# Optimization experiments

Measured on AMD Instinct MI355X. Metric: run time of the kernel, lower is better.

## Reference

```python
import math
import jax
import jax.numpy as jnp
from jax import lax
import numpy as np

D_MODEL = 1024
BATCH = 8
SEQ = 4096
DEPTH = 2
DEC_BATCH = 8
DEC_SEQ = 2048

GRID_W = 64
BLOCK = 128
HEAD_DIM = 64
MIX_WIDTH = D_MODEL
EPS = 1e-6
ROPE_THETA = 10000.0

A_HEADS = 4
A_KV = 2
WINDOW = 128
B_HEADS = 4
B_Q_RANK = 256
B_KV_RANK = 128
B_NOPE = 64
B_ROPE = 32
B_V = 64
C_HEADS = 4
C_KV = 2
D_HEADS = 4
D_QK = 32
D_V = 64

N_ALIBI = A_HEADS + D_HEADS

D_FF = 2816
CONV_W = 3

IN_SIZES = (
    A_HEADS * HEAD_DIM, A_KV * HEAD_DIM, A_KV * HEAD_DIM,
    B_Q_RANK, B_KV_RANK, B_ROPE,
    C_HEADS * HEAD_DIM, C_KV * HEAD_DIM, C_KV * HEAD_DIM,
    D_HEADS * 2 * D_QK, D_HEADS * 2 * D_QK, D_HEADS * D_V,
)
IN_WIDTH = sum(IN_SIZES)


def rms_norm(x, g):
    xf = x.astype(jnp.float32)
    y = xf * lax.rsqrt(jnp.mean(xf * xf, axis=-1, keepdims=True) + EPS)
    return (y * g.astype(jnp.float32)).astype(x.dtype)


def rope(x, pos):
    dim = x.shape[-1]
    half = dim // 2
    inv = ROPE_THETA ** (-jnp.arange(half, dtype=jnp.float32) * 2.0 / dim)
    ang = pos[:, None] * inv[None, :]
    cos = jnp.cos(ang)[:, None, :]
    sin = jnp.sin(ang)[:, None, :]
    xf = x.astype(jnp.float32)
    x1, x2 = xf[..., :half], xf[..., half:]
    return jnp.concatenate([x1 * cos - x2 * sin, x2 * cos + x1 * sin], axis=-1).astype(x.dtype)


def sweep_query_blocks(fn, qs):
    bsz, s_len = qs[0].shape[:2]
    nb = s_len // BLOCK
    blocks = tuple(jnp.swapaxes(a.reshape(bsz, nb, BLOCK, *a.shape[2:]), 0, 1) for a in qs)
    out = lax.map(fn, (jnp.arange(nb), *blocks))
    out = jnp.swapaxes(out, 0, 1)
    return out.reshape(bsz, s_len, *out.shape[3:])


def windowed_sink_attention(q, k, v, sink, slopes):
    bsz, s_len = q.shape[:2]
    nb = s_len // BLOCK
    grp = A_HEADS // A_KV
    qb = q.reshape(bsz, nb, BLOCK, A_KV, grp, HEAD_DIM)

    def band(t):
        tp = jnp.pad(t, ((0, 0), (BLOCK, BLOCK), (0, 0), (0, 0))).reshape(bsz, nb + 2, BLOCK, A_KV, HEAD_DIM)
        return jnp.concatenate([tp[:, :-2], tp[:, 1:-1], tp[:, 2:]], axis=2)

    kb, vb = band(k), band(v)
    s = jnp.einsum("bnqkgd,bnjkd->bnkgqj", qb, kb, preferred_element_type=jnp.float32) * (HEAD_DIM ** -0.5)
    blk = jnp.arange(nb)
    qpos = blk[:, None] * BLOCK + jnp.arange(BLOCK)[None, :]
    kpos = (blk[:, None] - 1) * BLOCK + jnp.arange(3 * BLOCK)[None, :]
    dist = jnp.abs(qpos[:, :, None] - kpos[:, None, :])
    valid = (dist <= WINDOW) & (kpos >= 0)[:, None, :] & (kpos < s_len)[:, None, :]
    m_h = slopes.reshape(A_KV, grp)[None, None, :, :, None, None]
    s = s - m_h * dist.astype(jnp.float32)[None, :, None, None]
    s = jnp.where(valid[None, :, None, None], s, -jnp.inf)
    sink_l = sink.astype(jnp.float32).reshape(A_KV, grp)[None, None, :, :, None, None]
    m = jnp.maximum(jnp.max(s, axis=-1, keepdims=True), sink_l)
    p = jnp.exp(s - m)
    p = p / (jnp.sum(p, axis=-1, keepdims=True) + jnp.exp(sink_l - m))
    o = jnp.einsum("bnkgqj,bnjkd->bnqkgd", p.astype(v.dtype), vb)
    return o.reshape(bsz, s_len, A_HEADS * HEAD_DIM)


def latent_attention(c_q, c_kv, k_rope_raw, q_norm, w_q_up, kv_norm, w_kv_up, pos):
    bsz, s_len = c_q.shape[:2]
    q = (rms_norm(c_q, q_norm) @ w_q_up).reshape(bsz, s_len, B_HEADS, B_NOPE + B_ROPE)
    q_nope = q[..., :B_NOPE]
    q_rope = rope(q[..., B_NOPE:], pos)
    kv = (rms_norm(c_kv, kv_norm) @ w_kv_up).reshape(bsz, s_len, B_HEADS, B_NOPE + B_V)
    k_nope, vh = kv[..., :B_NOPE], kv[..., B_NOPE:]
    k_rope = rope(k_rope_raw[:, :, None, :], pos)[:, :, 0]
    scale = (B_NOPE + B_ROPE) ** -0.5

    def block(args):
        _, qn, qr = args
        s = (jnp.einsum("bqhd,bshd->bhqs", qn, k_nope, preferred_element_type=jnp.float32)
             + jnp.einsum("bqhd,bsd->bhqs", qr, k_rope, preferred_element_type=jnp.float32)) * scale
        p = jax.nn.softmax(s, axis=-1).astype(vh.dtype)
        return jnp.einsum("bhqs,bshd->bqhd", p, vh)

    o = sweep_query_blocks(block, (q_nope, q_rope))
    return o.reshape(bsz, s_len, B_HEADS * B_V)


def axial_rope_gqa(q, k, v, q_norm, k_norm, row_pos, col_pos):
    bsz, s_len = q.shape[:2]
    grp = C_HEADS // C_KV
    half = HEAD_DIM // 2

    def prep(t, n_h, g):
        t = rms_norm(t.reshape(bsz, s_len, n_h, HEAD_DIM), g)
        return jnp.concatenate([rope(t[..., :half], row_pos), rope(t[..., half:], col_pos)], axis=-1)

    qh = prep(q, C_HEADS, q_norm).reshape(bsz, s_len, C_KV, grp, HEAD_DIM)
    kh = prep(k, C_KV, k_norm)
    vh = v.reshape(bsz, s_len, C_KV, HEAD_DIM)
    scale = HEAD_DIM ** -0.5

    def block(args):
        _, qb = args
        s = jnp.einsum("bqkgd,bskd->bkgqs", qb, kh, preferred_element_type=jnp.float32) * scale
        p = jax.nn.softmax(s, axis=-1).astype(vh.dtype)
        return jnp.einsum("bkgqs,bskd->bqkgd", p, vh)

    o = sweep_query_blocks(block, (qh,))
    return o.reshape(bsz, s_len, C_HEADS * HEAD_DIM)


def differential_attention(q, k, v, lq1, lk1, lq2, lk2, sub_norm, slopes, lam_init):
    bsz, s_len = q.shape[:2]
    f32 = jnp.float32
    qh = q.reshape(bsz, s_len, D_HEADS, 2, D_QK)
    kh = k.reshape(bsz, s_len, D_HEADS, 2, D_QK)
    vh = v.reshape(bsz, s_len, D_HEADS, D_V)
    lam = (jnp.exp(jnp.sum(lq1.astype(f32) * lk1.astype(f32)))
           - jnp.exp(jnp.sum(lq2.astype(f32) * lk2.astype(f32))) + lam_init)
    kpos = jnp.arange(s_len)
    scale = D_QK ** -0.5

    def block(args):
        i, qb = args
        s = jnp.einsum("bqhcd,bshcd->bhcqs", qb, kh, preferred_element_type=f32) * scale
        qpos = i * BLOCK + jnp.arange(BLOCK)
        dist = jnp.abs(qpos[:, None] - kpos[None, :]).astype(f32)
        s = s - slopes[None, :, None, None, None] * dist
        p = jax.nn.softmax(s, axis=-1)
        a = p[:, :, 0] - lam * p[:, :, 1]
        return jnp.einsum("bhqs,bshd->bqhd", a.astype(vh.dtype), vh)

    o = sweep_query_blocks(block, (qh,))
    o = rms_norm(o, sub_norm) * (1.0 - lam_init)
    return o.reshape(bsz, s_len, D_HEADS * D_V)


def conv_gated_mlp(x, w_up, b_up, conv_w, conv_b, w_down):
    h = x @ w_up + b_up
    hp = jnp.pad(h, ((0, 0), (CONV_W // 2, CONV_W // 2), (0, 0)))
    h = conv_w[0] * hp[:, :-2] + conv_w[1] * hp[:, 1:-1] + conv_w[2] * hp[:, 2:] + conv_b
    a, b = jnp.split(h, 2, axis=-1)
    return (jax.nn.silu(a) * b) @ w_down


def trunk(x, g_attn, w_in, a_sink, b_q_norm, b_w_q_up, b_kv_norm, b_w_kv_up, c_q_norm, c_k_norm,
          d_lambda_q1, d_lambda_k1, d_lambda_q2, d_lambda_k2, d_sub_norm, w_out,
          g_ffn, w_up, b_up, conv_w, conv_b, w_down, g_final):
    bsz, s_len, _ = x.shape
    f32 = jnp.float32
    pos = jnp.arange(s_len, dtype=f32)
    rows = s_len // GRID_W
    row_pos = jnp.broadcast_to(jnp.arange(rows, dtype=f32)[:, None], (rows, GRID_W)).reshape(s_len)
    col_pos = jnp.broadcast_to(jnp.arange(GRID_W, dtype=f32)[None, :], (rows, GRID_W)).reshape(s_len)
    slopes = 2.0 ** (-8.0 * (jnp.arange(N_ALIBI, dtype=f32) + 1.0) / N_ALIBI)
    split_at = np.cumsum(IN_SIZES)[:-1].tolist()
    for l in range(DEPTH):
        h = rms_norm(x, g_attn[l]) @ w_in[l]
        aq, ak, av, bcq, bckv, bkr, cq, ck, cv, dq, dk, dv = jnp.split(h, split_at, axis=-1)
        o_a = windowed_sink_attention(
            aq.reshape(bsz, s_len, A_HEADS, HEAD_DIM),
            ak.reshape(bsz, s_len, A_KV, HEAD_DIM),
            av.reshape(bsz, s_len, A_KV, HEAD_DIM),
            a_sink[l], slopes[:A_HEADS])
        o_b = latent_attention(bcq, bckv, bkr, b_q_norm[l], b_w_q_up[l], b_kv_norm[l], b_w_kv_up[l], pos)
        o_c = axial_rope_gqa(cq, ck, cv, c_q_norm[l], c_k_norm[l], row_pos, col_pos)
        lam_init = 0.8 - 0.6 * math.exp(-0.3 * l)
        o_d = differential_attention(dq, dk, dv, d_lambda_q1[l], d_lambda_k1[l], d_lambda_q2[l], d_lambda_k2[l],
                                     d_sub_norm[l], slopes[A_HEADS:], lam_init)
        x = x + jnp.concatenate([o_a, o_b, o_c, o_d], axis=-1) @ w_out[l]
        x = x + conv_gated_mlp(rms_norm(x, g_ffn[l]), w_up[l], b_up[l], conv_w[l], conv_b[l], w_down[l])
    return rms_norm(x, g_final)


def setup_inputs(seed: int = 0) -> dict:
    key = jax.random.key(seed)
    ks = jax.random.split(key, 24)
    f32 = jnp.float32
    L = DEPTH

    def nrm(k, shape, scale):
        return jax.random.normal(k, shape, f32) * scale

    def gain(k, shape):
        return 1.0 + 0.05 * jax.random.normal(k, shape, f32)

    return {
        "x_prompt": nrm(ks[0], (BATCH, SEQ, D_MODEL), 1.0),
        "x_sample": nrm(ks[1], (DEC_BATCH, DEC_SEQ, D_MODEL), 1.0),
        "g_attn": gain(ks[2], (L, D_MODEL)),
        "w_in": nrm(ks[3], (L, D_MODEL, IN_WIDTH), D_MODEL ** -0.5),
        "a_sink": nrm(ks[4], (L, A_HEADS), 0.5),
        "b_q_norm": gain(ks[5], (L, B_Q_RANK)),
        "b_w_q_up": nrm(ks[6], (L, B_Q_RANK, B_HEADS * (B_NOPE + B_ROPE)), B_Q_RANK ** -0.5),
        "b_kv_norm": gain(ks[7], (L, B_KV_RANK)),
        "b_w_kv_up": nrm(ks[8], (L, B_KV_RANK, B_HEADS * (B_NOPE + B_V)), B_KV_RANK ** -0.5),
        "c_q_norm": gain(ks[9], (L, HEAD_DIM)),
# ... rest of the reference not shown
```

## Files before the change

### kernel.hip

```cpp
#include <hip/hip_runtime.h>
#include <hip/hip_cooperative_groups.h>
#include <cstdio>
#include <cstdint>
namespace cg = cooperative_groups;

#ifndef SUBMASK
#define SUBMASK 0xffff
#endif
#ifndef SUB2B
#define SUB2B 7
#endif
#ifndef ATMODE
#define ATMODE 15
#endif
#ifndef PROBE_ATTN
#define PROBE_ATTN 1
#endif
#ifndef PROBE_GEMM
#define PROBE_GEMM 1
#endif
#ifndef PROBE_P0
#define PROBE_P0 1
#endif
#ifndef PROBE_BAR
// ... 142 lines not shown
            PG8_WAIT_V(8); PG8_WAIT_L(0); PG8_BAR; PG8_MMA(0, 0, At, B0); PG8_MMA(0, 1, At, B1); PG8_BAR; PG8_SCHED;
            PG8_LDA(At, 1, 1); PG8_STAGE(PG8_SB(1, 0), b3, voffB); PG8_STAGE(PG8_SB(1, 1), b3 + hstepB, voffB); PG8_STAGE(PG8_SA(1, 0), a3, voffA);
            PG8_WAIT_V(8); PG8_WAIT_L(0); PG8_BAR; PG8_MMA(1, 0, At, B0); PG8_MMA(1, 1, At, B1); PG8_BAR; PG8_SCHED;
            } else {
            PG8_LDB(B0, 0, 0); PG8_SCHED; PG8_LDA(At, 0, 0); PG8_STAGE(PG8_SA(1, 1), a1 + hstepA, voffA);
            PG8_WAIT_L(8); PG8_BAR; PG8_WAIT_L(0); PG8_MMA(0, 0, At, B0); PG8_BAR; PG8_SCHED;
            PG8_LDB(B1, 0, 1); PG8_STAGE(PG8_SB(0, 0), b2, voffB);
            PG8_BAR; PG8_WAIT_L(0); PG8_MMA(0, 1, At, B1); PG8_BAR;
            PG8_LDA(At, 0, 1); PG8_STAGE(PG8_SA(0, 0), a2, voffA);
            PG8_BAR; PG8_WAIT_L(0); PG8_MMA(1, 0, At, B0); PG8_BAR; PG8_SCHED;
            PG8_STAGE(PG8_SB(0, 1), b2 + hstepB, voffB);
            PG8_WAIT_V(6); PG8_BAR; PG8_MMA(1, 1, At, B1); PG8_BAR;
            PG8_LDB(B0, 1, 0); PG8_SCHED; PG8_LDA(At, 1, 0); PG8_STAGE(PG8_SA(0, 1), a2 + hstepA, voffA);
            PG8_WAIT_L(8); PG8_BAR; PG8_WAIT_L(0); PG8_MMA(0, 0, At, B0); PG8_BAR; PG8_SCHED;
            PG8_LDB(B1, 1, 1); PG8_STAGE(PG8_SB(1, 0), b3, voffB);
            PG8_BAR; PG8_WAIT_L(0); PG8_MMA(0, 1, At, B1); PG8_BAR;
            PG8_LDA(At, 1, 1); PG8_STAGE(PG8_SA(1, 0), a3, voffA);
            PG8_BAR; PG8_WAIT_L(0); PG8_MMA(1, 0, At, B0); PG8_BAR; PG8_SCHED;
            PG8_STAGE(PG8_SB(1, 1), b3 + hstepB, voffB);
            PG8_WAIT_V(6); PG8_BAR; PG8_MMA(1, 1, At, B1); PG8_BAR;
            }
        }
        if constexpr (ALIGN_EPI) { if (wr == 0) PG8_BAR; }
        E(acc, cur, wr, wc);
        if (!has_next) break;
#pragma unroll
        for (int a = 0; a < 2; ++a)
#pragma unroll
            for (int b = 0; b < 2; ++b)
#pragma unroll
                for (int m = 0; m < 4; ++m)
#pragma unroll
                    for (int n = 0; n < 2; ++n) acc[a][b][m][n] = (f32x4){0.f, 0.f, 0.f, 0.f};
        cur = nxt; cA = nA; cB = nB; ++ui;
        if constexpr (ALIGN_EPI) { if (wr == 1) PG8_BAR; }
    }
    PG8_WAIT_V(0);
    if constexpr (!ALIGN_EPI) { if (wr == 0) PG8_BAR; }
    PG8_BAR;
#undef PG8_SA
#undef PG8_SB
#undef PG8_STAGE
#undef PG8_LDA
#undef PG8_LDB
#undef PG8_MMA
#undef PG8_WAIT_V
#undef PG8_WAIT_L
#undef PG8_BAR
#undef PG8_SCHED
}
}

struct Order {
    int nM, nN, nwg, G, c;
    DI void init(int nM_, int nN_) { nM = nM_; nN = nN_; nwg = nM * nN; G = gridDim.x; c = blockIdx.x; }
    DI bool next(int i, int& pm, int& pn) const {
        const long L = (long)i * G + c; if (L >= nwg) return false;
        int wgid = (int)L; { const int q = nwg / 8, r = nwg % 8, xcd = wgid % 8, off = wgid / 8; wgid = (xcd < r ? xcd * (q + 1) : r * (q + 1) + (xcd - r) * q) + off; }
        const int nig = 8 * nN, gid = wgid / nig, fm = gid * 8, gsz = (nM - fm) < 8 ? (nM - fm) : 8;
        pm = fm + ((wgid % nig) % gsz); pn = (wgid % nig) / gsz; return true;
    }
};
struct SchedStd {
    Order o; const char* A; const char* B; long astride, bstride;
    DI bool next(int i, pg8::Unit& u) const { int pm, pn; if (!o.next(i, pm, pn)) return false; u.pm = pm; u.pn = pn; u.A = A + pm * astride; u.B = B + pn * bstride; return true; }
};
struct SchedInproj {
    Order o; const char* XB; const char* W;
    DI bool next(int i, pg8::Unit& u) const { int pm, pn; if (!o.next(i, pm, pn)) return false; u.pm = pm; u.pn = pn;
        const char* xt = XB + (long)pm * 256 * DMODEL * 2;
        if (pn < 7) { u.A = xt; u.B = W + (long)pn * 256 * DMODEL * 2; } else { u.A = W + (long)(1792 + 256 * (pn - 7)) * DMODEL * 2; u.B = xt; }
        return true; }
};
template <int MODE>
struct EpiScaleStore {
    bf16_t* O; int ldo; const float* rsum; float invn; int ncols; float* sq0; float* sq1;
    DI void operator()(f32x4 (&acc)[2][2][4][2], const pg8::Unit& u, int wr, int wc) const { (*this)(acc, 256 * u.pm, 256 * u.pn, wr, wc); }
    DI void operator()(f32x4 (&acc)[2][2][4][2], int row0, int col0, int wr, int wc) const {
        const int lane_ = lane_id(), fr = lane_ & 15, fq = lane_ >> 4;
        float cs[2][8];
        if (MODE == 1) {
#pragma unroll
            for (int bj = 0; bj < 2; ++bj)
#pragma unroll
                for (int j = 0; j < 8; ++j) cs[bj][j] = rsqrtf(gptr(rsum)[(unsigned)(col0 + 128 * bj + 32 * wc + 8 * fq + j)] * invn + EPS);
        }
#pragma unroll
        for (int ai = 0; ai < 2; ++ai)
#pragma unroll
            for (int m = 0; m < 4; ++m) {
                const int row = row0 + 128 * ai + 64 * wr + 16 * m + fr;
                float rs = 1.f, ssq = 0.f;
                if (MODE == 0) rs = rsqrtf(gptr(rsum)[(unsigned)row] * invn + EPS);
#pragma unroll
                for (int bj = 0; bj < 2; ++bj) {
                    const int col = col0 + 128 * bj + 32 * wc + 8 * fq;
                    if (col >= ncols) continue;
                    f32x4 v0 = acc[ai][bj][m][0], v1 = acc[ai][bj][m][1];
                    if (MODE == 0) { v0 = v0 * rs; v1 = v1 * rs; }
                    else { v0 = v0 * (f32x4){cs[bj][0], cs[bj][1], cs[bj][2], cs[bj][3]}; v1 = v1 * (f32x4){cs[bj][4], cs[bj][5], cs[bj][6], cs[bj][7]}; }
                    u32x4 w; w.x = pk2(v0[0], v0[1]); w.y = pk2(v0[2], v0[3]); w.z = pk2(v1[0], v1[1]); w.w = pk2(v1[2], v1[3]);
                    *(GAS u32x4*)(gptr(O) + (unsigned)(row * ldo + col)) = w;
                    if (MODE == 0 && sq0 && (col0 == 512 || (col0 == 768 && bj == 0)))
                        ssq += (v0[0] * v0[0] + v0[1] * v0[1]) + (v0[2] * v0[2] + v0[3] * v0[3]) + (v1[0] * v1[0] + v1[1] * v1[1]) + (v1[2] * v1[2] + v1[3] * v1[3]);
                }
                if (MODE == 0 && sq0 && (col0 == 512 || col0 == 768)) {
                    ssq += __shfl_xor(ssq, 16); ssq += __shfl_xor(ssq, 32);
                    if (fq == 0 && (col0 == 512 || wc < 4)) atomicAdd((col0 == 512 ? sq0 : sq1) + row, ssq);
                }
                asm volatile("" ::: "memory");
            }
    }
};
// ... 399 lines not shown
#pragma unroll
    for (int r = 1; r < 16; ++r) mx = fmaxf(mx, s[0][r]);
#pragma unroll
    for (int r = 0; r < 16; ++r) mx = fmaxf(mx, s[1][r]);
    mx = fmaxf(mx, __shfl_xor(mx, 32));
    if (first || __any(mx > 8.f)) {
        const float dl = first ? mx : fmaxf(mx, 0.f);
        mhat += dl;
#pragma unroll
        for (int blk = 0; blk < 2; ++blk)
#pragma unroll
            for (int r = 0; r < 16; ++r) s[blk][r] -= dl;
        const float f = first ? 1.f : __builtin_amdgcn_exp2f(-dl);
        l *= f;
#pragma unroll
        for (int d = 0; d < 2; ++d)
#pragma unroll
            for (int r = 0; r < 16; ++r) o[d][r] *= f;
    }
    float ps = 0.f;
#pragma unroll
    for (int blk = 0; blk < 2; ++blk)
#pragma unroll
        for (int r = 0; r < 16; ++r) { const float p = __builtin_amdgcn_exp2f(s[blk][r]); s[blk][r] = p; ps += p; }
    l += ps;
    bf16x8 pf[2][2];
#pragma unroll
    for (int blk = 0; blk < 2; ++blk)
#pragma unroll
        for (int kk = 0; kk < 2; ++kk) {
            u32x4 pw; pw.x = pk2(s[blk][8 * kk + 0], s[blk][8 * kk + 1]); pw.y = pk2(s[blk][8 * kk + 2], s[blk][8 * kk + 3]);
            pw.z = pk2(s[blk][8 * kk + 4], s[blk][8 * kk + 5]); pw.w = pk2(s[blk][8 * kk + 6], s[blk][8 * kk + 7]);
            pf[blk][kk] = __builtin_bit_cast(bf16x8, pw);
        }
    bf16x8 vA[2][2], vB[2][2];
#pragma unroll
    for (int kk = 0; kk < 2; ++kk)
#pragma unroll
        for (int d = 0; d < 2; ++d) vA[d][kk] = *(const LAS bf16x8*)(vbuf + ((32 * d + r32) * AT_VLD + 16 * kk + 8 * hi) * 2);
#pragma unroll
    for (int kk = 0; kk < 2; ++kk)
#pragma unroll
        for (int d = 0; d < 2; ++d) vB[d][kk] = *(const LAS bf16x8*)(vbuf + ((32 * d + r32) * AT_VLD + 32 + 16 * kk + 8 * hi) * 2);
#pragma unroll
    for (int kk = 0; kk < 2; ++kk)
#pragma unroll
        for (int d = 0; d < 2; ++d) o[d] = __builtin_amdgcn_mfma_f32_32x32x16_bf16(vA[d][kk], pf[0][kk], o[d], 0, 0, 0);
#pragma unroll
    for (int kk = 0; kk < 2; ++kk)
#pragma unroll
        for (int d = 0; d < 2; ++d) o[d] = __builtin_amdgcn_mfma_f32_32x32x16_bf16(vB[d][kk], pf[1][kk], o[d], 0, 0, 0);
}

DI void attn_d_post(f32x16 (&s)[2], float& mhat, float& l, f32x16 (&o)[2], bf16x8 (&pf)[2][2], const bool diag, const float adj, const float adj32, const float dq, const float slope2, const bool first) {
    if (!diag) {
        const float sref0 = mhat - adj, sref1 = sref0 - adj32;
#pragma unroll
        for (int r = 0; r < 16; ++r) { s[0][r] -= sref0; s[1][r] -= sref1; }
    } else {
#pragma unroll
        for (int blk = 0; blk < 2; ++blk)
#pragma unroll
            for (int r = 0; r < 16; ++r) s[blk][r] = s[blk][r] - slope2 * fabsf(dq - (float)(32 * blk + (r & 3) + 8 * (r >> 2))) - mhat;
    }
    float mx = s[0][0];
#pragma unroll
    for (int r = 1; r < 16; ++r) mx = fmaxf(mx, s[0][r]);
#pragma unroll
    for (int r = 0; r < 16; ++r) mx = fmaxf(mx, s[1][r]);
    mx = fmaxf(mx, __shfl_xor(mx, 32));
    if (first || __any(mx > 8.f)) {
        const float dl = first ? mx : fmaxf(mx, 0.f);
        mhat += dl;
#pragma unroll
        for (int blk = 0; blk < 2; ++blk)
#pragma unroll
            for (int r = 0; r < 16; ++r) s[blk][r] -= dl;
        const float f = first ? 1.f : __builtin_amdgcn_exp2f(-dl);
        l *= f;
#pragma unroll
        for (int d = 0; d < 2; ++d)
#pragma unroll
            for (int r = 0; r < 16; ++r) o[d][r] *= f;
    }
    float ps = 0.f;
#pragma unroll
    for (int blk = 0; blk < 2; ++blk)
#pragma unroll
        for (int r = 0; r < 16; ++r) { const float p = __builtin_amdgcn_exp2f(s[blk][r]); s[blk][r] = p; ps += p; }
    l += ps;
#pragma unroll
    for (int blk = 0; blk < 2; ++blk)
#pragma unroll
        for (int kk = 0; kk < 2; ++kk) {
            u32x4 pw; pw.x = pk2(s[blk][8 * kk + 0], s[blk][8 * kk + 1]); pw.y = pk2(s[blk][8 * kk + 2], s[blk][8 * kk + 3]);
            pw.z = pk2(s[blk][8 * kk + 4], s[blk][8 * kk + 5]); pw.w = pk2(s[blk][8 * kk + 6], s[blk][8 * kk + 7]);
            pf[blk][kk] = __builtin_bit_cast(bf16x8, pw);
        }
}
DI void attn_tile_d2(const bf16x8* qf, const LAS unsigned char* kb, const LAS unsigned char* vbuf, float& m0, float& l0, f32x16 (&o0)[2], float& m1, float& l1, f32x16 (&o1)[2],
                     const f32x16& pat, const bool diag, const float adj, const float adj32, float dq, float slope2, int r32, int hi, const bool first) {
    f32x16 s0[2], s1[2];
    {
        bf16x8 kf[2][4];
#pragma unroll
        for (int d0 = 0; d0 < 4; ++d0)
#pragma unroll
            for (int blk = 0; blk < 2; ++blk) kf[blk][d0] = *(const LAS bf16x8*)(kb + ((32 * blk + r32) * AT_KLD + 16 * d0 + 8 * hi) * 2);
        if (!diag) {
#pragma unroll
            for (int d0 = 0; d0 < 2; ++d0)
#pragma unroll
                for (int blk = 0; blk < 2; ++blk) {
                    s0[blk] = __builtin_amdgcn_mfma_f32_32x32x16_bf16(kf[blk][d0], qf[d0], d0 == 0 ? pat : s0[blk], 0, 0, 0);
                    s1[blk] = __builtin_amdgcn_mfma_f32_32x32x16_bf16(kf[blk][2 + d0], qf[2 + d0], d0 == 0 ? pat : s1[blk], 0, 0, 0);
                }
        } else {
            const f32x16 zero16 = {0.f, 0.f, 0.f, 0.f, 0.f, 0.f, 0.f, 0.f, 0.f, 0.f, 0.f, 0.f, 0.f, 0.f, 0.f, 0.f};
#pragma unroll
            for (int d0 = 0; d0 < 2; ++d0)
#pragma unroll
                for (int blk = 0; blk < 2; ++blk) {
                    s0[blk] = __builtin_amdgcn_mfma_f32_32x32x16_bf16(kf[blk][d0], qf[d0], d0 == 0 ? zero16 : s0[blk], 0, 0, 0);
                    s1[blk] = __builtin_amdgcn_mfma_f32_32x32x16_bf16(kf[blk][2 + d0], qf[2 + d0], d0 == 0 ? zero16 : s1[blk], 0, 0, 0);
                }
        }
    }
    bf16x8 pf0[2][2], pf1[2][2];
    attn_d_post(s0, m0, l0, o0, pf0, diag, adj, adj32, dq, slope2, first);
    float dq1 = dq; asm volatile("" : "+v"(dq1));
    attn_d_post(s1, m1, l1, o1, pf1, diag, adj, adj32, dq1, slope2, first);
#pragma unroll
    for (int blk = 0; blk < 2; ++blk) {
        bf16x8 vf[2][2];
#pragma unroll
        for (int kk = 0; kk < 2; ++kk)
#pragma unroll
            for (int d = 0; d < 2; ++d) vf[kk][d] = *(const LAS bf16x8*)(vbuf + ((32 * d + r32) * AT_VLD + 32 * blk + 16 * kk + 8 * hi) * 2);
#pragma unroll
        for (int kk = 0; kk < 2; ++kk)
#pragma unroll
            for (int d = 0; d < 2; ++d) {
                o0[d] = __builtin_amdgcn_mfma_f32_32x32x16_bf16(vf[kk][d], pf0[blk][kk], o0[d], 0, 0, 0);
                o1[d] = __builtin_amdgcn_mfma_f32_32x32x16_bf16(vf[kk][d], pf1[blk][kk], o1[d], 0, 0, 0);
            }
    }
}

DI void attn_d2_x(const bf16x8* qf, const LAS unsigned char* kb, f32x16 (&s1)[2], bf16x8 (&pf0)[2][2], float& m0, float& l0, f32x16 (&o0)[2],
                  const f32x16& pat, const bool diag, const float adj, const float adj32, float dq, float slope2, int r32, int hi, const bool first) {
    f32x16 s0[2];
    {
        bf16x8 kf[2][4];
#pragma unroll
        for (int d0 = 0; d0 < 4; ++d0)
#pragma unroll
            for (int blk = 0; blk < 2; ++blk) kf[blk][d0] = *(const LAS bf16x8*)(kb + ((32 * blk + r32) * AT_KLD + 16 * d0 + 8 * hi) * 2);
        if (!diag) {
#pragma unroll
            for (int d0 = 0; d0 < 2; ++d0)
#pragma unroll
                for (int blk = 0; blk < 2; ++blk) {
                    s0[blk] = __builtin_amdgcn_mfma_f32_32x32x16_bf16(kf[blk][d0], qf[d0], d0 == 0 ? pat : s0[blk], 0, 0, 0);
                    s1[blk] = __builtin_amdgcn_mfma_f32_32x32x16_bf16(kf[blk][2 + d0], qf[2 + d0], d0 == 0 ? pat : s1[blk], 0, 0, 0);
                }
        } else {
            const f32x16 zero16 = {0.f, 0.f, 0.f, 0.f, 0.f, 0.f, 0.f, 0.f, 0.f, 0.f, 0.f, 0.f, 0.f, 0.f, 0.f, 0.f};
#pragma unroll
            for (int d0 = 0; d0 < 2; ++d0)
#pragma unroll
                for (int blk = 0; blk < 2; ++blk) {
                    s0[blk] = __builtin_amdgcn_mfma_f32_32x32x16_bf16(kf[blk][d0], qf[d0], d0 == 0 ? zero16 : s0[blk], 0, 0, 0);
                    s1[blk] = __builtin_amdgcn_mfma_f32_32x32x16_bf16(kf[blk][2 + d0], qf[2 + d0], d0 == 0 ? zero16 : s1[blk], 0, 0, 0);
                }
        }
    }
    attn_d_post(s0, m0, l0, o0, pf0, diag, adj, adj32, dq, slope2, first);
}
DI void attn_d2_y(const LAS unsigned char* vbuf, f32x16 (&s1)[2], const bf16x8 (&pf0)[2][2], float& m1, float& l1, f32x16 (&o1)[2], f32x16 (&o0)[2],
                  const bool diag, const float adj, const float adj32, float dq, float slope2, int r32, int hi, const bool first) {
    bf16x8 pf1[2][2];
    attn_d_post(s1, m1, l1, o1, pf1, diag, adj, adj32, dq, slope2, first);
#pragma unroll
    for (int blk = 0; blk < 2; ++blk) {
        bf16x8 vf[2][2];
#pragma unroll
        for (int kk = 0; kk < 2; ++kk)
#pragma unroll
            for (int d = 0; d < 2; ++d) vf[kk][d] = *(const LAS bf16x8*)(vbuf + ((32 * d + r32) * AT_VLD + 32 * blk + 16 * kk + 8 * hi) * 2);
#pragma unroll
        for (int kk = 0; kk < 2; ++kk)
#pragma unroll
            for (int d = 0; d < 2; ++d) {
                o0[d] = __builtin_amdgcn_mfma_f32_32x32x16_bf16(vf[kk][d], pf0[blk][kk], o0[d], 0, 0, 0);
                o1[d] = __builtin_amdgcn_mfma_f32_32x32x16_bf16(vf[kk][d], pf1[blk][kk], o1[d], 0, 0, 0);
            }
    }
}

template <int MODE>
DI void attn_unit(const AttnArgs& a, unsigned char* smem_, int tid) {
    LAS unsigned char* smem = (LAS unsigned char*)smem_;
    constexpr int NQF = (MODE == 1) ? 6 : 4;
    constexpr bool DIST2 = false;
    const int lane = tid & 63, w = __builtin_amdgcn_readfirstlane(tid >> 6), r32 = lane & 31, hi = lane >> 5;
    constexpr bool SPLIT = (MODE == 3);
    const int grp = w >> 2;
    const int qw = a.q0 + 32 * w;
    const long qrow = a.row0 + qw + r32;
    bf16x8 qf[NQF];
#pragma unroll
    for (int d0 = 0; d0 < NQF; ++d0) qf[d0] = *(const GAS bf16x8*)(gptr(a.Q) + qrow * a.ldq + 16 * d0 + 8 * hi);
    int tb = 0, te = a.S / 64;
    if (MODE == 0) { const int lo = a.q0 - 128, hi_ = a.q0 + 384; tb = (lo < 0 ? 0 : lo) / 64; te = (hi_ > a.S ? a.S : hi_) / 64; }
    const int kkey = tid >> 3, kch = tid & 7;
    const GAS bf16_t* kp = gptr(a.K) + (a.row0 + kkey) * (long)a.ldk + kch * 8;
    const GAS bf16_t* k2p = gptr(a.K2) + (a.row0 + (tid >> 2)) * (long)a.ldk2 + (tid & 3) * 8;
    const GAS bf16_t* vp = gptr(a.VT) + (long)(tid >> 3) * MTOK + a.row0 + (tid & 7) * 8;
    const int kdst = (kkey * AT_KLD + kch * 8) * 2, k2dst = ((tid >> 2) * AT_KLD + 64 + (tid & 3) * 8) * 2, vdst = ((tid >> 3) * AT_VLD + 16 * ((tid & 7) >> 1) + 4 * (tid & 1)) * 2;
    u32x4 kr, k2r, vr;
    kr = *(const GAS u32x4*)(kp + (long)tb * 64 * a.ldk);
    if (MODE == 1 && tid < 256) k2r = *(const GAS u32x4*)(k2p + (long)tb * 64 * a.ldk2);
    vr = *(const GAS u32x4*)(vp + tb * 64);
    *(LAS u32x4*)(smem + kdst) = kr;
    if (MODE == 1 && tid < 256) *(LAS u32x4*)(smem + k2dst) = k2r;
    *(LAS u32x2*)(smem + AT_VOFF + vdst) = (u32x2){vr.x, vr.y}; *(LAS u32x2*)(smem + AT_VOFF + vdst + 16) = (u32x2){vr.z, vr.w};
    if (DIST2 && tb + 1 < te) {
        kr = *(const GAS u32x4*)(kp + (long)(tb + 1) * 64 * a.ldk);
        if (MODE == 1 && tid < 256) k2r = *(const GAS u32x4*)(k2p + (long)(tb + 1) * 64 * a.ldk2);
        vr = *(const GAS u32x4*)(vp + (tb + 1) * 64);
    }
    __syncthreads();
    float m0 = 0.f, l0 = 0.f, m1 = 0.f, l1 = 0.f;
    if (MODE == 0) { m0 = a.sink2; l0 = hi == 0 ? 1.f : 0.f; }
    f32x16 o0[2], o1[2], ng0, ng1, pat;
#pragma unroll
    for (int r = 0; r < 16; ++r) { ng0[r] = -m0; ng1[r] = 0.f; }
    bool flipped = false;
    if (MODE == 3) {
#pragma unroll
        for (int r = 0; r < 16; ++r) pat[r] = a.slope2 * (float)((r & 3) + 8 * (r >> 2));
    }
#pragma unroll
    for (int d = 0; d < 2; ++d)
#pragma unroll
        for (int r = 0; r < 16; ++r) { o0[d][r] = 0.f; o1[d][r] = 0.f; }
    auto step = [&](const int t, u32x4& xk, u32x4& xk2, u32x4& xv, u32x4& yk, u32x4& yk2, u32x4& yv) __attribute__((always_inline)) {
        const int cur = (t - tb) & 1;
        const bool more = (t + 1 < te);
        const bool more2 = (t + 2 < te);
        if (DIST2 ? more2 : more) {
            const int tl = t + (DIST2 ? 2 : 1);
            yk = *(const GAS u32x4*)(kp + (long)tl * 64 * a.ldk);
            if (MODE == 1 && tid < 256) yk2 = *(const GAS u32x4*)(k2p + (long)tl * 64 * a.ldk2);
            yv = *(const GAS u32x4*)(vp + tl * 64);
        }
        const LAS unsigned char* kb = smem + cur * AT_KBUF;
        const LAS unsigned char* vb = smem + AT_VOFF + cur * AT_VBUF;
        const int k0 = t * 64;
        bool active = true;
        if (MODE == 0) active = (k0 + 63 >= qw - 128) && (k0 <= qw + 31 + 128);
        if (SPLIT && MODE == 3) {
            f32x16 s1d[2]; bf16x8 pf0d[2][2];
            const float dq = (float)(qw + r32 - k0 - 4 * hi);
            const bool first = (t == tb);
            const bool right = (k0 > qw + 31), diag = !right && !(k0 + 63 < qw);
            if (right && !flipped) {
#pragma unroll
                for (int r = 0; r < 16; ++r) { pat[r] = -pat[r]; asm volatile("" : "+v"(pat[r])); }
                flipped = true;
            }
            const float adj = right ? a.slope2 * dq : -a.slope2 * dq;
            const float adj32 = right ? -32.f * a.slope2 : 32.f * a.slope2;
            attn_d2_x(qf, kb, s1d, pf0d, m0, l0, o0, pat, diag, adj, adj32, dq, a.slope2, r32, hi, first);
            if (grp == 1 && more) {
                LAS unsigned char* nb = smem + (cur ^ 1) * AT_KBUF;
                *(LAS u32x4*)(nb + kdst) = xk;
                *(LAS u32x2*)(smem + AT_VOFF + (cur ^ 1) * AT_VBUF + vdst) = (u32x2){xv.x, xv.y}; *(LAS u32x2*)(smem + AT_VOFF + (cur ^ 1) * AT_VBUF + vdst + 16) = (u32x2){xv.z, xv.w};
            }
            asm volatile("s_waitcnt lgkmcnt(0)" ::: "memory"); __builtin_amdgcn_s_barrier(); asm volatile("" ::: "memory");
            float dq1 = dq; asm volatile("" : "+v"(dq1));
            attn_d2_y(vb, s1d, pf0d, m1, l1, o1, o0, diag, adj, adj32, dq1, a.slope2, r32, hi, first);
            if (grp == 0 && more) {
                LAS unsigned char* nb = smem + (cur ^ 1) * AT_KBUF;
                *(LAS u32x4*)(nb + kdst) = xk;
                *(LAS u32x2*)(smem + AT_VOFF + (cur ^ 1) * AT_VBUF + vdst) = (u32x2){xv.x, xv.y}; *(LAS u32x2*)(smem + AT_VOFF + (cur ^ 1) * AT_VBUF + vdst + 16) = (u32x2){xv.z, xv.w};
            }
            asm volatile("s_waitcnt lgkmcnt(0)" ::: "memory"); __builtin_amdgcn_s_barrier(); asm volatile("" ::: "memory");
            return;
        }
        if (SPLIT && MODE != 3) {
            f32x16 sp[2];
            if (active) {
                const float dq = (float)(qw + r32 - k0 - 4 * hi);
                const bool first = (MODE != 0) && (t == tb);
                if (MODE == 0) attn_tile_x<4, 0, true, true>(qf, kb, sp, m0, ng0, l0, o0, dq, a.slope2, r32, hi, first);
                else if (MODE == 1) attn_tile_x<6, 0, false, false>(qf, kb, sp, m0, ng0, l0, o0, dq, a.slope2, r32, hi, first);
                else attn_tile_x<4, 0, false, false>(qf, kb, sp, m0, ng0, l0, o0, dq, a.slope2, r32, hi, first);
            }
            if (grp == 1 && more) {
                LAS unsigned char* nb = smem + (cur ^ 1) * AT_KBUF;
                *(LAS u32x4*)(nb + kdst) = xk;
                if (MODE == 1 && tid < 256) *(LAS u32x4*)(nb + k2dst) = xk2;
                *(LAS u32x2*)(smem + AT_VOFF + (cur ^ 1) * AT_VBUF + vdst) = (u32x2){xv.x, xv.y}; *(LAS u32x2*)(smem + AT_VOFF + (cur ^ 1) * AT_VBUF + vdst + 16) = (u32x2){xv.z, xv.w};
            }
            asm volatile("s_waitcnt lgkmcnt(0)" ::: "memory"); __builtin_amdgcn_s_barrier(); asm volatile("" ::: "memory");
            if (active) attn_tile_y(sp, vb, l0, o0, r32, hi);
            if (grp == 0 && more) {
                LAS unsigned char* nb = smem + (cur ^ 1) * AT_KBUF;
                *(LAS u32x4*)(nb + kdst) = xk;
                if (MODE == 1 && tid < 256) *(LAS u32x4*)(nb + k2dst) = xk2;
                *(LAS u32x2*)(smem + AT_VOFF + (cur ^ 1) * AT_VBUF + vdst) = (u32x2){xv.x, xv.y}; *(LAS u32x2*)(smem + AT_VOFF + (cur ^ 1) * AT_VBUF + vdst + 16) = (u32x2){xv.z, xv.w};
            }
            asm volatile("s_waitcnt lgkmcnt(0)" ::: "memory"); __builtin_amdgcn_s_barrier(); asm volatile("" ::: "memory");
            return;
        }
        if (active) {
            const float dq = (float)(qw + r32 - k0 - 4 * hi);
            const bool first = (MODE != 0) && (t == tb);
            if (MODE == 0) attn_tile<4, 0, true, true>(qf, kb, vb, m0, ng0, l0, o0, dq, a.slope2, r32, hi, first);
            else if (MODE == 1) attn_tile<6, 0, false, false>(qf, kb, vb, m0, ng0, l0, o0, dq, a.slope2, r32, hi, first);
            else if (MODE == 2) attn_tile<4, 0, false, false>(qf, kb, vb, m0, ng0, l0, o0, dq, a.slope2, r32, hi, first);
            else {
                const bool right = (k0 > qw + 31), diag = !right && !(k0 + 63 < qw);
                if (right && !flipped) {
#pragma unroll
                    for (int r = 0; r < 16; ++r) { pat[r] = -pat[r]; asm volatile("" : "+v"(pat[r])); }
                    flipped = true;
                }
                const float adj = right ? a.slope2 * dq : -a.slope2 * dq;
                const float adj32 = right ? -32.f * a.slope2 : 32.f * a.slope2;
                attn_tile_d2(qf, kb, vb, m0, l0, o0, m1, l1, o1, pat, diag, adj, adj32, dq, a.slope2, r32, hi, first);
            }
        }
        if (more) {
            LAS unsigned char* nb = smem + (cur ^ 1) * AT_KBUF;
            *(LAS u32x4*)(nb + kdst) = xk;
            if (MODE == 1 && tid < 256) *(LAS u32x4*)(nb + k2dst) = xk2;
            *(LAS u32x2*)(smem + AT_VOFF + (cur ^ 1) * AT_VBUF + vdst) = (u32x2){xv.x, xv.y}; *(LAS u32x2*)(smem + AT_VOFF + (cur ^ 1) * AT_VBUF + vdst + 16) = (u32x2){xv.z, xv.w};
        }
        asm volatile("s_waitcnt lgkmcnt(0)" ::: "memory"); __builtin_amdgcn_s_barrier(); asm volatile("" ::: "memory");
    };
    u32x4 kn, k2n, vn;
    if (SPLIT && grp == 1) { __builtin_amdgcn_s_barrier(); asm volatile("" ::: "memory"); }
    if (DIST2) {
        for (int t = tb; t < te; t += 2) {
            step(t, kr, k2r, vr, kn, k2n, vn);
            if (t + 1 < te) step(t + 1, kn, k2n, vn, kr, k2r, vr);
        }
    } else {
        for (int t = tb; t < te; ++t) step(t, kr, k2r, vr, kr, k2r, vr);
    }
    if (SPLIT && grp == 0) { __builtin_amdgcn_s_barrier(); asm volatile("" ::: "memory"); }
    l0 += __shfl_xor(l0, 32);
    const float i0 = 1.f / l0;
    GAS bf16_t* op = gptr(a.O) + qrow * DMODEL;
    if (MODE != 3) {
#pragma unroll
        for (int d = 0; d < 2; ++d)
#pragma unroll
            for (int g4 = 0; g4 < 4; ++g4) {
                u32x2 wv; wv.x = pk2(o0[d][4 * g4] * i0, o0[d][4 * g4 + 1] * i0); wv.y = pk2(o0[d][4 * g4 + 2] * i0, o0[d][4 * g4 + 3] * i0);
                *(GAS u32x2*)(op + 32 * d + 8 * g4 + 4 * hi) = wv;
            }
    } else {
        l1 += __shfl_xor(l1, 32);
        const float i1 = a.lam / l1;
        float ss = 0.f;
#pragma unroll
        for (int d = 0; d < 2; ++d)
#pragma unroll
            for (int r = 0; r < 16; ++r) { const float v = o0[d][r] * i0 - o1[d][r] * i1; o0[d][r] = v; ss += v * v; }
        ss += __shfl_xor(ss, 32);
        const float rn = rsqrtf(ss * (1.f / 64.f) + EPS) * a.post;
#pragma unroll
        for (int d = 0; d < 2; ++d)
#pragma unroll
            for (int g4 = 0; g4 < 4; ++g4) {
                const int dd = 32 * d + 8 * g4 + 4 * hi;
                const f32x4 gn = *(const GAS f32x4*)(gptr(a.subn) + dd);
                u32x2 wv; wv.x = pk2(o0[d][4 * g4] * rn * gn[0], o0[d][4 * g4 + 1] * rn * gn[1]); wv.y = pk2(o0[d][4 * g4 + 2] * rn * gn[2], o0[d][4 * g4 + 3] * rn * gn[3]);
                *(GAS u32x2*)(op + dd) = wv;
            }
    }
}
// ... 439 lines not shown
                    if (wid == 0) { \
                        const int ln_ = lane_id(); \
                        unsigned* cb_ = ctl + CW_ATTN_CTR + 1024 * rep + 64 * (4 * l + QI); \
                        const unsigned c_ = (ln_ < 8) ? __hip_atomic_load(cb_ + ((myx + ln_) & 7), __ATOMIC_RELAXED, __HIP_MEMORY_SCOPE_AGENT) : (unsigned)(NUNITS); \
                        const unsigned long long m_ = __ballot(c_ < (unsigned)(NUNITS)); \
                        int res_ = -1; \
                        if (m_) { const int x_ = (myx + (__ffsll((long long)m_) - 1)) & 7; \
                            unsigned u_ = 0u; if (ln_ == 0) u_ = atomicAdd(cb_ + x_, 1u); u_ = (unsigned)__shfl((int)u_, 0); \
                            res_ = (u_ < (unsigned)(NUNITS)) ? ((x_ << 8) | (int)u_) : -2; } \
                        if (ln_ == 0) *sh_u = res_; \
                    } \
                    __syncthreads(); \
                    const int r_ = *sh_u; \
                    __syncthreads(); \
                    if (r_ == -1) break; \
                    if (r_ == -2) continue; \
                    const int xcd = r_ >> 8, u = r_ & 255; \
                    int h, qb, S; long row0; \
                      \
                    if (u < (NP)) { const int ix = (u >> 4) * 8 + xcd; h = ((NUNITS) == 96) ? (ix & 3) : 2 * (ix & 1); qb = u & 15; row0 = (long)(((NUNITS) == 96) ? (ix >> 2) : (ix >> 1)) * SEQP; S = SEQP; } \
                    else { const int v = u - (NP); const int ix = (v >> 3) * 8 + xcd; h = ((NUNITS) == 96) ? (ix & 3) : 2 * (ix & 1); qb = v & 7; row0 = MPROMPT + (long)(((NUNITS) == 96) ? (ix >> 2) : (ix >> 1)) * SEQS; S = SEQS; } \
                    AttnArgs a; \
                    a.row0 = row0; a.S = S; a.q0 = qb * 256; a.K2 = H; a.ldk2 = 0; a.sink2 = 0.f; a.lam = 0.f; a.post = 0.f; a.subn = inptr(p, 15); a.slope2 = 0.f; \
                    BODY \
                }
                const int myx = (int)(xb_xcc_id() & 7u);
                for (int rep = 0; rep < PROBE_ATTN; ++rep) {
                if ((ATMODE & 8) && (rep == 0 || (PROBE_WHICH & 8))) ATTN_QUEUE(0, 96, 64, {
                    a.Q = H + 1280 + h * 64; a.ldq = HW; a.K = H + 1536 + h * 64; a.ldk = HW; a.VT = VT + (long)(256 + h * 64) * MTOK; a.O = ATT + 768 + h * 64;
                    a.slope2 = exp2f(-(float)(h + 5)) * LOG2E; a.lam = lam; a.post = 1.f - lam_init; a.subn = inptr(p, 15) + l * 64;
                    attn_unit<3>(a, smem, wid * 64 + lane_id()); })
                if ((ATMODE & 2) && (rep == 0 || (PROBE_WHICH & 2))) ATTN_QUEUE(1, 96, 64, {
                    a.Q = QB + h * 96; a.ldq = 384; a.K = KBN + h * 64; a.ldk = 256; a.K2 = H + 896; a.ldk2 = HW; a.VT = VT + (long)(512 + h * 64) * MTOK; a.O = ATT + 256 + h * 64;
                    attn_unit<1>(a, smem, wid * 64 + lane_id()); })
                if ((ATMODE & 4) && (rep == 0 || (PROBE_WHICH & 4))) ATTN_QUEUE(2, 48, 32, {
                    a.Q = H + 1024 + h * 64; a.ldq = HW; a.K = H + 384 + (h >> 1) * 64; a.ldk = HW; a.VT = VT + (long)(128 + (h >> 1) * 64) * MTOK; a.O = ATT + 512 + h * 64;
                    attn_unit_pairC(a, smem, wid * 64 + lane_id()); })
                if ((ATMODE & 1) && (rep == 0 || (PROBE_WHICH & 1))) ATTN_QUEUE(3, 96, 64, {
                    a.Q = H + h * 64; a.ldq = HW; a.K = H + 256 + (h >> 1) * 64; a.ldk = HW; a.VT = VT + (long)((h >> 1) * 64) * MTOK; a.O = ATT + h * 64;
                    a.slope2 = exp2f(-(float)(h + 1)) * LOG2E; a.sink2 = inptr(p, 4)[l * 4 + h] * LOG2E;
                    attn_unit<0>(a, smem, wid * 64 + lane_id()); })
                }
#undef ATTN_QUEUE
            } else if (sub == 4 && (SUBMASK & 16)) {
                EpiResid E{l == 0 ? inptr(p, 0) : pout, l == 0 ? inptr(p, 1) : pout + (long)MPROMPT * DMODEL, pout, XB, rs_ffn};
                SchedStd S; S.o.init(192, 4); S.A = (const char*)ATT; S.B = (const char*)(wl + WL_OUT); S.astride = 256L * DMODEL * 2; S.bstride = 256L * DMODEL * 2;
                pg8::gemm_phase<false>(lds3, wid, DMODEL, DMODEL, DMODEL, S, E);
            } else if (sub == 5 && (SUBMASK & 32)) {
                EpiConvGate E{Gb, rs_ffn, inptr(p, 19) + (long)l * DFF2, (const float*)(ws + WS_CP) + (long)l * DFF * 8, (float*)(smem + LDS_XCH)};
                SchedStd S; S.o.init(194, 22); S.A = (const char*)(XB - DMODEL); S.B = (const char*)(wl + WL_UP); S.astride = 254L * DMODEL * 2; S.bstride = 256L * DMODEL * 2;
                pg8::gemm_phase<true>(lds3, wid, DMODEL, DMODEL, DMODEL, S, E); if (PROBE_GEMM > 1) pg8::gemm_phase<true>(lds3, wid, DMODEL, DMODEL, DMODEL, S, E);
            } else if (sub == 6 && (SUBMASK & 64)) {
                EpiResid E{pout, pout + (long)MPROMPT * DMODEL, pout, XB, l == 0 ? stat + ST_ATTN1 * MTOK : nullptr};
                SchedStd S; S.o.init(192, 4); S.A = (const char*)Gb; S.B = (const char*)(wl + WL_DOWN); S.astride = 256L * DFF * 2; S.bstride = 256L * DFF * 2;
                pg8::gemm_phase<false>(lds3, wid, DFF, DFF, DFF, S, E);
            }
        }
}

__global__ void __launch_bounds__(NTHREADS) fwd_kernel(Params p) {
    extern __shared__ __attribute__((aligned(16))) unsigned char smem[];
    const int wid = __builtin_amdgcn_readfirstlane((int)(threadIdx.x >> 6));
    const int lo = p.ph_lo, hi = p.ph_hi;
    if (lo < -5) cg::this_grid().sync();
    { volatile LAS unsigned* st0 = (volatile LAS unsigned*)((LAS unsigned char*)smem + LDS_MISC + 16); if (wid == 0 && lane_id() < 4) st0[lane_id()] = 0u; }
    __syncthreads();
    const XcdBarrier xbar = xcd_barrier_post((unsigned*)(p.ws + WS_CTL) + CW_XBAR, (volatile LAS unsigned*)((LAS unsigned char*)smem + LDS_MISC + 16), wid);
#define RUN(k) if (lo <= (k) && (k) < hi && (k) != 2 && (k) != 9) { run_phase<k>(p, wid, smem); if ((k) == 0 && PROBE_P0 > 1) run_phase<k>(p, wid, smem); if ((k) + 1 < hi) { for (int r_ = 0; r_ < PROBE_BAR; ++r_) xcd_barrier(xbar, wid); } }
    RUN(0) RUN(1) RUN(2) RUN(3) RUN(4) RUN(5) RUN(6) RUN(7) RUN(8) RUN(9) RUN(10) RUN(11) RUN(12) RUN(13) RUN(14) RUN(15)
#undef RUN
}

extern "C" void kernel_launch(void* const* d_in, const int* in_sizes, int n_in, void* d_out, int out_size, void* d_ws, size_t ws_size, hipStream_t stream) {
    static int grid = 0;
    if (grid == 0) {
        if (n_in != 24 || out_size != MTOK * DMODEL || ws_size < WS_END) { fprintf(stderr, "kernel_launch: unexpected shapes (n_in %d out %d ws %zu)\n", n_in, out_size, ws_size); grid = -1; return; }
        int dev = 0, cus = 0, per_cu = 0;
        hipGetDevice(&dev);
        hipDeviceGetAttribute(&cus, hipDeviceAttributeMultiprocessorCount, dev);
        if (hipFuncSetAttribute((const void*)fwd_kernel, hipFuncAttributeMaxDynamicSharedMemorySize, LDS_BYTES) != hipSuccess) { fprintf(stderr, "hipFuncSetAttribute failed\n"); grid = -1; return; }
        hipOccupancyMaxActiveBlocksPerMultiprocessor(&per_cu, (const void*)fwd_kernel, NTHREADS, LDS_BYTES);
        if (per_cu < 1) per_cu = 1;
        if (per_cu > 1) per_cu = 1;
        grid = cus * per_cu;
    }
    if (grid < 0) return;
    hipMemsetAsync((char*)d_ws + WS_CTL, 0, 32768, stream);
    Params p{};
    for (int i = 0; i < 24; ++i) p.in[i] = (const float*)d_in[i];
    p.out = (float*)d_out; p.ws = (unsigned char*)d_ws;
#if ONE_LAUNCH
    p.ph_lo = 0; p.ph_hi = NPHASES;
    void* args[] = {&p};
    hipError_t e = hipLaunchCooperativeKernel((const void*)fwd_kernel, dim3(grid), dim3(NTHREADS), args, LDS_BYTES, stream);
    if (e != hipSuccess) fprintf(stderr, "cooperative launch failed: %s (grid %d)\n", hipGetErrorString(e), grid);
#else
    for (int ph = 0; ph < NPHASES; ++ph) {
        p.ph_lo = ph; p.ph_hi = ph + 1;
        hipLaunchKernelGGL(fwd_kernel, dim3(grid), dim3(NTHREADS), LDS_BYTES, stream, p);
    }
#endif
}
```

Measured before the change: 4.887 ms.

## Revert split differential-attention tile path and reverse down-proj tile order

```diff
diff --git a/kernel.hip b/kernel.hip
--- a/kernel.hip
+++ b/kernel.hip
@@ -218,13 +218,13 @@
 }
 
 struct Order {
-    int nM, nN, nwg, G, c;
-    DI void init(int nM_, int nN_) { nM = nM_; nN = nN_; nwg = nM * nN; G = gridDim.x; c = blockIdx.x; }
+    int nM, nN, nwg, G, c, rev;
+    DI void init(int nM_, int nN_, int rev_ = 0) { nM = nM_; nN = nN_; nwg = nM * nN; G = gridDim.x; c = blockIdx.x; rev = rev_; }
     DI bool next(int i, int& pm, int& pn) const {
         const long L = (long)i * G + c; if (L >= nwg) return false;
         int wgid = (int)L; { const int q = nwg / 8, r = nwg % 8, xcd = wgid % 8, off = wgid / 8; wgid = (xcd < r ? xcd * (q + 1) : r * (q + 1) + (xcd - r) * q) + off; }
         const int nig = 8 * nN, gid = wgid / nig, fm = gid * 8, gsz = (nM - fm) < 8 ? (nM - fm) : 8;
-        pm = fm + ((wgid % nig) % gsz); pn = (wgid % nig) / gsz; return true;
+        pm = fm + ((wgid % nig) % gsz); pn = (wgid % nig) / gsz; if (rev) pm = nM - 1 - pm; return true;
     }
 };
 struct SchedStd {
@@ -730,159 +730,13 @@
         for (int d = 0; d < 2; ++d) o[d] = __builtin_amdgcn_mfma_f32_32x32x16_bf16(vB[d][kk], pf[1][kk], o[d], 0, 0, 0);
 }
 
-DI void attn_d_post(f32x16 (&s)[2], float& mhat, float& l, f32x16 (&o)[2], bf16x8 (&pf)[2][2], const bool diag, const float adj, const float adj32, const float dq, const float slope2, const bool first) {
-    if (!diag) {
-        const float sref0 = mhat - adj, sref1 = sref0 - adj32;
-#pragma unroll
-        for (int r = 0; r < 16; ++r) { s[0][r] -= sref0; s[1][r] -= sref1; }
-    } else {
-#pragma unroll
-        for (int blk = 0; blk < 2; ++blk)
-#pragma unroll
-            for (int r = 0; r < 16; ++r) s[blk][r] = s[blk][r] - slope2 * fabsf(dq - (float)(32 * blk + (r & 3) + 8 * (r >> 2))) - mhat;
-    }
-    float mx = s[0][0];
-#pragma unroll
-    for (int r = 1; r < 16; ++r) mx = fmaxf(mx, s[0][r]);
-#pragma unroll
-    for (int r = 0; r < 16; ++r) mx = fmaxf(mx, s[1][r]);
-    mx = fmaxf(mx, __shfl_xor(mx, 32));
-    if (first || __any(mx > 8.f)) {
-        const float dl = first ? mx : fmaxf(mx, 0.f);
-        mhat += dl;
-#pragma unroll
-        for (int blk = 0; blk < 2; ++blk)
-#pragma unroll
-            for (int r = 0; r < 16; ++r) s[blk][r] -= dl;
-        const float f = first ? 1.f : __builtin_amdgcn_exp2f(-dl);
-        l *= f;
-#pragma unroll
-        for (int d = 0; d < 2; ++d)
-#pragma unroll
-            for (int r = 0; r < 16; ++r) o[d][r] *= f;
-    }
-    float ps = 0.f;
-#pragma unroll
-    for (int blk = 0; blk < 2; ++blk)
-#pragma unroll
-        for (int r = 0; r < 16; ++r) { const float p = __builtin_amdgcn_exp2f(s[blk][r]); s[blk][r] = p; ps += p; }
-    l += ps;
-#pragma unroll
-    for (int blk = 0; blk < 2; ++blk)
-#pragma unroll
-        for (int kk = 0; kk < 2; ++kk) {
-            u32x4 pw; pw.x = pk2(s[blk][8 * kk + 0], s[blk][8 * kk + 1]); pw.y = pk2(s[blk][8 * kk + 2], s[blk][8 * kk + 3]);
-            pw.z = pk2(s[blk][8 * kk + 4], s[blk][8 * kk + 5]); pw.w = pk2(s[blk][8 * kk + 6], s[blk][8 * kk + 7]);
-            pf[blk][kk] = __builtin_bit_cast(bf16x8, pw);
-        }
-}
-DI void attn_tile_d2(const bf16x8* qf, const LAS unsigned char* kb, const LAS unsigned char* vbuf, float& m0, float& l0, f32x16 (&o0)[2], float& m1, float& l1, f32x16 (&o1)[2],
-                     const f32x16& pat, const bool diag, const float adj, const float adj32, float dq, float slope2, int r32, int hi, const bool first) {
-    f32x16 s0[2], s1[2];
-    {
-        bf16x8 kf[2][4];
-#pragma unroll
-        for (int d0 = 0; d0 < 4; ++d0)
-#pragma unroll
-            for (int blk = 0; blk < 2; ++blk) kf[blk][d0] = *(const LAS bf16x8*)(kb + ((32 * blk + r32) * AT_KLD + 16 * d0 + 8 * hi) * 2);
-        if (!diag) {
-#pragma unroll
-            for (int d0 = 0; d0 < 2; ++d0)
-#pragma unroll
-                for (int blk = 0; blk < 2; ++blk) {
-                    s0[blk] = __builtin_amdgcn_mfma_f32_32x32x16_bf16(kf[blk][d0], qf[d0], d0 == 0 ? pat : s0[blk], 0, 0, 0);
-                    s1[blk] = __builtin_amdgcn_mfma_f32_32x32x16_bf16(kf[blk][2 + d0], qf[2 + d0], d0 == 0 ? pat : s1[blk], 0, 0, 0);
-                }
-        } else {
-            const f32x16 zero16 = {0.f, 0.f, 0.f, 0.f, 0.f, 0.f, 0.f, 0.f, 0.f, 0.f, 0.f, 0.f, 0.f, 0.f, 0.f, 0.f};
-#pragma unroll
-            for (int d0 = 0; d0 < 2; ++d0)
-#pragma unroll
-                for (int blk = 0; blk < 2; ++blk) {
-                    s0[blk] = __builtin_amdgcn_mfma_f32_32x32x16_bf16(kf[blk][d0], qf[d0], d0 == 0 ? zero16 : s0[blk], 0, 0, 0);
-                    s1[blk] = __builtin_amdgcn_mfma_f32_32x32x16_bf16(kf[blk][2 + d0], qf[2 + d0], d0 == 0 ? zero16 : s1[blk], 0, 0, 0);
-                }
-        }
-    }
-    bf16x8 pf0[2][2], pf1[2][2];
-    attn_d_post(s0, m0, l0, o0, pf0, diag, adj, adj32, dq, slope2, first);
-    float dq1 = dq; asm volatile("" : "+v"(dq1));
-    attn_d_post(s1, m1, l1, o1, pf1, diag, adj, adj32, dq1, slope2, first);
-#pragma unroll
-    for (int blk = 0; blk < 2; ++blk) {
-        bf16x8 vf[2][2];
-#pragma unroll
-        for (int kk = 0; kk < 2; ++kk)
-#pragma unroll
-            for (int d = 0; d < 2; ++d) vf[kk][d] = *(const LAS bf16x8*)(vbuf + ((32 * d + r32) * AT_VLD + 32 * blk + 16 * kk + 8 * hi) * 2);
-#pragma unroll
-        for (int kk = 0; kk < 2; ++kk)
-#pragma unroll
-            for (int d = 0; d < 2; ++d) {
-                o0[d] = __builtin_amdgcn_mfma_f32_32x32x16_bf16(vf[kk][d], pf0[blk][kk], o0[d], 0, 0, 0);
-                o1[d] = __builtin_amdgcn_mfma_f32_32x32x16_bf16(vf[kk][d], pf1[blk][kk], o1[d], 0, 0, 0);
-            }
-    }
-}
-
-DI void attn_d2_x(const bf16x8* qf, const LAS unsigned char* kb, f32x16 (&s1)[2], bf16x8 (&pf0)[2][2], float& m0, float& l0, f32x16 (&o0)[2],
-                  const f32x16& pat, const bool diag, const float adj, const float adj32, float dq, float slope2, int r32, int hi, const bool first) {
-    f32x16 s0[2];
-    {
-        bf16x8 kf[2][4];
-#pragma unroll
-        for (int d0 = 0; d0 < 4; ++d0)
-#pragma unroll
-            for (int blk = 0; blk < 2; ++blk) kf[blk][d0] = *(const LAS bf16x8*)(kb + ((32 * blk + r32) * AT_KLD + 16 * d0 + 8 * hi) * 2);
-        if (!diag) {
-#pragma unroll
-            for (int d0 = 0; d0 < 2; ++d0)
-#pragma unroll
-                for (int blk = 0; blk < 2; ++blk) {
-                    s0[blk] = __builtin_amdgcn_mfma_f32_32x32x16_bf16(kf[blk][d0], qf[d0], d0 == 0 ? pat : s0[blk], 0, 0, 0);
-                    s1[blk] = __builtin_amdgcn_mfma_f32_32x32x16_bf16(kf[blk][2 + d0], qf[2 + d0], d0 == 0 ? pat : s1[blk], 0, 0, 0);
-                }
-        } else {
-            const f32x16 zero16 = {0.f, 0.f, 0.f, 0.f, 0.f, 0.f, 0.f, 0.f, 0.f, 0.f, 0.f, 0.f, 0.f, 0.f, 0.f, 0.f};
-#pragma unroll
-            for (int d0 = 0; d0 < 2; ++d0)
-#pragma unroll
-                for (int blk = 0; blk < 2; ++blk) {
-                    s0[blk] = __builtin_amdgcn_mfma_f32_32x32x16_bf16(kf[blk][d0], qf[d0], d0 == 0 ? zero16 : s0[blk], 0, 0, 0);
-                    s1[blk] = __builtin_amdgcn_mfma_f32_32x32x16_bf16(kf[blk][2 + d0], qf[2 + d0], d0 == 0 ? zero16 : s1[blk], 0, 0, 0);
-                }
-        }
-    }
-    attn_d_post(s0, m0, l0, o0, pf0, diag, adj, adj32, dq, slope2, first);
-}
-DI void attn_d2_y(const LAS unsigned char* vbuf, f32x16 (&s1)[2], const bf16x8 (&pf0)[2][2], float& m1, float& l1, f32x16 (&o1)[2], f32x16 (&o0)[2],
-                  const bool diag, const float adj, const float adj32, float dq, float slope2, int r32, int hi, const bool first) {
-    bf16x8 pf1[2][2];
-    attn_d_post(s1, m1, l1, o1, pf1, diag, adj, adj32, dq, slope2, first);
-#pragma unroll
-    for (int blk = 0; blk < 2; ++blk) {
-        bf16x8 vf[2][2];
-#pragma unroll
-        for (int kk = 0; kk < 2; ++kk)
-#pragma unroll
-            for (int d = 0; d < 2; ++d) vf[kk][d] = *(const LAS bf16x8*)(vbuf + ((32 * d + r32) * AT_VLD + 32 * blk + 16 * kk + 8 * hi) * 2);
-#pragma unroll
-        for (int kk = 0; kk < 2; ++kk)
-#pragma unroll
-            for (int d = 0; d < 2; ++d) {
-                o0[d] = __builtin_amdgcn_mfma_f32_32x32x16_bf16(vf[kk][d], pf0[blk][kk], o0[d], 0, 0, 0);
-                o1[d] = __builtin_amdgcn_mfma_f32_32x32x16_bf16(vf[kk][d], pf1[blk][kk], o1[d], 0, 0, 0);
-            }
-    }
-}
-
 template <int MODE>
 DI void attn_unit(const AttnArgs& a, unsigned char* smem_, int tid) {
     LAS unsigned char* smem = (LAS unsigned char*)smem_;
     constexpr int NQF = (MODE == 1) ? 6 : 4;
     constexpr bool DIST2 = false;
     const int lane = tid & 63, w = __builtin_amdgcn_readfirstlane(tid >> 6), r32 = lane & 31, hi = lane >> 5;
-    constexpr bool SPLIT = (MODE == 3);
+    constexpr bool SPLIT = false;
     const int grp = w >> 2;
     const int qw = a.q0 + 32 * w;
     const long qrow = a.row0 + qw + r32;
@@ -938,36 +792,7 @@
         const int k0 = t * 64;
         bool active = true;
         if (MODE == 0) active = (k0 + 63 >= qw - 128) && (k0 <= qw + 31 + 128);
-        if (SPLIT && MODE == 3) {
-            f32x16 s1d[2]; bf16x8 pf0d[2][2];
-            const float dq = (float)(qw + r32 - k0 - 4 * hi);
-            const bool first = (t == tb);
-            const bool right = (k0 > qw + 31), diag = !right && !(k0 + 63 < qw);
-            if (right && !flipped) {
-#pragma unroll
-                for (int r = 0; r < 16; ++r) { pat[r] = -pat[r]; asm volatile("" : "+v"(pat[r])); }
-                flipped = true;
-            }
-            const float adj = right ? a.slope2 * dq : -a.slope2 * dq;
-            const float adj32 = right ? -32.f * a.slope2 : 32.f * a.slope2;
-            attn_d2_x(qf, kb, s1d, pf0d, m0, l0, o0, pat, diag, adj, adj32, dq, a.slope2, r32, hi, first);
-            if (grp == 1 && more) {
-                LAS unsigned char* nb = smem + (cur ^ 1) * AT_KBUF;
-                *(LAS u32x4*)(nb + kdst) = xk;
-                *(LAS u32x2*)(smem + AT_VOFF + (cur ^ 1) * AT_VBUF + vdst) = (u32x2){xv.x, xv.y}; *(LAS u32x2*)(smem + AT_VOFF + (cur ^ 1) * AT_VBUF + vdst + 16) = (u32x2){xv.z, xv.w};
-            }
-            asm volatile("s_waitcnt lgkmcnt(0)" ::: "memory"); __builtin_amdgcn_s_barrier(); asm volatile("" ::: "memory");
-            float dq1 = dq; asm volatile("" : "+v"(dq1));
-            attn_d2_y(vb, s1d, pf0d, m1, l1, o1, o0, diag, adj, adj32, dq1, a.slope2, r32, hi, first);
-            if (grp == 0 && more) {
-                LAS unsigned char* nb = smem + (cur ^ 1) * AT_KBUF;
-                *(LAS u32x4*)(nb + kdst) = xk;
-                *(LAS u32x2*)(smem + AT_VOFF + (cur ^ 1) * AT_VBUF + vdst) = (u32x2){xv.x, xv.y}; *(LAS u32x2*)(smem + AT_VOFF + (cur ^ 1) * AT_VBUF + vdst + 16) = (u32x2){xv.z, xv.w};
-            }
-            asm volatile("s_waitcnt lgkmcnt(0)" ::: "memory"); __builtin_amdgcn_s_barrier(); asm volatile("" ::: "memory");
-            return;
-        }
-        if (SPLIT && MODE != 3) {
+        if (SPLIT) {
             f32x16 sp[2];
             if (active) {
                 const float dq = (float)(qw + r32 - k0 - 4 * hi);
@@ -1008,7 +833,10 @@
                 }
                 const float adj = right ? a.slope2 * dq : -a.slope2 * dq;
                 const float adj32 = right ? -32.f * a.slope2 : 32.f * a.slope2;
-                attn_tile_d2(qf, kb, vb, m0, l0, o0, m1, l1, o1, pat, diag, adj, adj32, dq, a.slope2, r32, hi, first);
+                attn_tile_d<0>(qf, kb, vb, m0, l0, o0, pat, diag, adj, adj32, dq, a.slope2, r32, hi, first);
+                __builtin_amdgcn_sched_barrier(0);
+                float dq1 = dq; asm volatile("" : "+v"(dq1));
+                attn_tile_d<2>(qf, kb, vb, m1, l1, o1, pat, diag, adj, adj32, dq1, a.slope2, r32, hi, first);
             }
         }
         if (more) {
@@ -1554,7 +1382,7 @@
                 pg8::gemm_phase<true>(lds3, wid, DMODEL, DMODEL, DMODEL, S, E); if (PROBE_GEMM > 1) pg8::gemm_phase<true>(lds3, wid, DMODEL, DMODEL, DMODEL, S, E);
             } else if (sub == 6 && (SUBMASK & 64)) {
                 EpiResid E{pout, pout + (long)MPROMPT * DMODEL, pout, XB, l == 0 ? stat + ST_ATTN1 * MTOK : nullptr};
-                SchedStd S; S.o.init(192, 4); S.A = (const char*)Gb; S.B = (const char*)(wl + WL_DOWN); S.astride = 256L * DFF * 2; S.bstride = 256L * DFF * 2;
+                SchedStd S; S.o.init(192, 4, 1); S.A = (const char*)Gb; S.B = (const char*)(wl + WL_DOWN); S.astride = 256L * DFF * 2; S.bstride = 256L * DFF * 2;
                 pg8::gemm_phase<false>(lds3, wid, DFF, DFF, DFF, S, E);
             }
         }
```

After: 4.865 ms. No clear change (-0.4%).
